# Kernel tuning notes

Measured on AMD Instinct MI355X. Metric: run time of the kernel, lower is better.

Reference implementation:

```python
import math
import jax, jax.numpy as jnp
from jax import lax
import numpy as np

D_MODEL = 1024
BATCH = 2
SEQ = 8192
DEPTH = 2

NORM_EPS = 1e-6
MASK_VALUE = -1e30
D_FF = 2816
N_BRANCHES = 4
BRANCH_WIDTH = 512

HG_HEADS = 4
HG_KDIM = 128
HG_VDIM = BRANCH_WIDTH // HG_HEADS
HG_CHUNK = 64

S5_GROUP = 16
S5_GROUPS = BRANCH_WIDTH // S5_GROUP
S5_STATE = 64
S5_DT_MIN = 1e-3
S5_DT_MAX = 1e-1

CONV_CH = BRANCH_WIDTH
CONV_WIDTH = 31

ATT_HEAD_DIM = 128
ATT_CONFIGS = ((128, 1), (512, 4), (2048, 16))
ATT_GROUPS = len(ATT_CONFIGS)
ATT_HEADS_PER_GROUP = BRANCH_WIDTH // ATT_HEAD_DIM
ATT_HEADS = ATT_GROUPS * ATT_HEADS_PER_GROUP
ATT_QBLOCK = 128
ROPE_THETA = 500000.0
ROPE_DIM = ATT_HEAD_DIM // 4

IN_SPLITS = (HG_HEADS * HG_KDIM, HG_HEADS * HG_KDIM, HG_HEADS * HG_VDIM, HG_HEADS * HG_VDIM,
             BRANCH_WIDTH, 2 * CONV_CH, 3 * ATT_HEADS * ATT_HEAD_DIM, N_BRANCHES * D_MODEL)
IN_WIDTH = int(sum(IN_SPLITS))
IN_SPLIT_POINTS = tuple(int(v) for v in np.cumsum(IN_SPLITS)[:-1])


def _rmsnorm(x, gain):
    xf = x.astype(jnp.float32)
    y = xf * lax.rsqrt(jnp.mean(xf * xf, axis=-1, keepdims=True) + NORM_EPS)
    return (y * gain.astype(jnp.float32)).astype(x.dtype)


def _layernorm(x, gain, bias):
    xf = x.astype(jnp.float32)
    xc = xf - jnp.mean(xf, axis=-1, keepdims=True)
    var = jnp.mean(xc * xc, axis=-1, keepdims=True)
    y = xc * lax.rsqrt(var + NORM_EPS) * gain.astype(jnp.float32) + bias.astype(jnp.float32)
    return y.astype(x.dtype)


def _swiglu(x, w_gate, w_up, w_down):
    return (jax.nn.silu(x @ w_gate) * (x @ w_up)) @ w_down


def _hgrn2(q, f, i, g, lb, gnorm):
    f32 = jnp.float32
    Bsz, L, _ = q.shape
    n_chunks = L // HG_CHUNK
    f = f.astype(f32)
    lb = lb.astype(f32)
    qf = jax.nn.silu(q.astype(f32)) * (HG_KDIM ** -0.5)
    kf = (1.0 - lb) * jax.nn.sigmoid(-f)
    logf = jnp.log(lb + (1.0 - lb) * jax.nn.sigmoid(f))

    def heads(t, d):
        return t.reshape(Bsz, n_chunks, HG_CHUNK, HG_HEADS, d).transpose(1, 0, 3, 2, 4)

    qs, ks, gs = heads(qf, HG_KDIM), heads(kf, HG_KDIM), heads(logf, HG_KDIM)
    vs = heads(i.astype(f32), HG_VDIM)
    causal = jnp.tril(jnp.ones((HG_CHUNK, HG_CHUNK), dtype=bool))[:, :, None]

    def chunk_step(state, inp):
        qc, kc, vc, gc = inp
        b = jnp.cumsum(gc, axis=2)
        o_inter = jnp.einsum('bhck,bhkv->bhcv', qc * jnp.exp(b), state)
        rel = b[:, :, :, None, :] - b[:, :, None, :, :]
        decay = jnp.where(causal, jnp.exp(jnp.minimum(rel, 0.0)), 0.0)
        att = jnp.einsum('bhtk,bhsk,bhtsk->bhts', qc, kc, decay)
        o_intra = jnp.einsum('bhts,bhsv->bhtv', att, vc)
        b_last = b[:, :, -1:, :]
        new_state = jnp.exp(b_last[:, :, 0, :])[..., None] * state + jnp.einsum(
            'bhsk,bhsv->bhkv', kc * jnp.exp(b_last - b), vc)
        return new_state, o_inter + o_intra

    s0 = jnp.zeros((Bsz, HG_HEADS, HG_KDIM, HG_VDIM), f32)
    _, o = lax.scan(chunk_step, s0, (qs, ks, vs, gs))
    o = o.transpose(1, 0, 3, 2, 4).reshape(Bsz, L, HG_HEADS, HG_VDIM)
    o = o * lax.rsqrt(jnp.mean(o * o, axis=-1, keepdims=True) + NORM_EPS)
    o = o * gnorm.astype(f32).reshape(HG_HEADS, HG_VDIM)
    o = o.reshape(Bsz, L, HG_HEADS * HG_VDIM) * jax.nn.silu(g.astype(f32))
    return o.astype(q.dtype)


def _s5(u, a_re, a_im, log_dt, b_re, b_im, c_re, c_im, d_skip, w_glu):
    f32 = jnp.float32
    Bsz, L, _ = u.shape
    uf = u.astype(f32)
    a_re = a_re.astype(f32)
    a_im = a_im.astype(f32)
    b_re, b_im, c_re, c_im = (t.astype(f32) for t in (b_re, b_im, c_re, c_im))
    dt = jnp.exp(log_dt.astype(f32))[:, None]
    mag = jnp.exp(a_re * dt)
    ab_re = mag * jnp.cos(a_im * dt)
    ab_im = mag * jnp.sin(a_im * dt)
    den = a_re * a_re + a_im * a_im
    zr = ((ab_re - 1.0) * a_re + ab_im * a_im) / den
    zi = (ab_im * a_re - (ab_re - 1.0) * a_im) / den
    bb_re = zr[..., None] * b_re - zi[..., None] * b_im
    bb_im = zr[..., None] * b_im + zi[..., None] * b_re
    ug = uf.reshape(Bsz, L, S5_GROUPS, S5_GROUP)
    bu_re = jnp.einsum('blgc,gpc->blgp', ug, bb_re)
    bu_im = jnp.einsum('blgc,gpc->blgp', ug, bb_im)
    abar_re = jnp.broadcast_to(ab_re, bu_re.shape)
    abar_im = jnp.broadcast_to(ab_im, bu_im.shape)

    def combine(e1, e2):
        a1r, a1i, b1r, b1i = e1
        a2r, a2i, b2r, b2i = e2
        return (a2r * a1r - a2i * a1i, a2r * a1i + a2i * a1r,
                a2r * b1r - a2i * b1i + b2r, a2r * b1i + a2i * b1r + b2i)

    _, _, xr, xi = lax.associative_scan(combine, (abar_re, abar_im, bu_re, bu_im), axis=1)
    y = jnp.einsum('blgp,gcp->blgc', xr, c_re) - jnp.einsum('blgp,gcp->blgc', xi, c_im)
    y = y.reshape(Bsz, L, BRANCH_WIDTH) + d_skip.astype(f32) * uf
    z = jax.nn.gelu(y)
    za, zg = jnp.split(z @ w_glu.astype(f32), 2, axis=-1)
    return (za * jax.nn.sigmoid(zg)).astype(u.dtype)


def _conformer_conv(u, conv_w, conv_b, ln_g, ln_b):
    a, b = jnp.split(u, 2, axis=-1)
    z = a * jax.nn.sigmoid(b)
    z = lax.conv_general_dilated(
        z, conv_w[:, None, :].astype(z.dtype), window_strides=(1,),
        padding=((CONV_WIDTH - 1, 0),), dimension_numbers=('NWC', 'WIO', 'NWC'),
        feature_group_count=CONV_CH) + conv_b
    z = _layernorm(z, ln_g, ln_b)
    return jax.nn.silu(z)


def _partial_rope(x, positions):
    half = ROPE_DIM // 2
    inv_freq = ROPE_THETA ** (-jnp.arange(half, dtype=jnp.float32) / half)
    ang = positions.astype(jnp.float32)[..., None] * inv_freq
    cos = jnp.cos(ang)[:, :, None, :]
    sin = jnp.sin(ang)[:, :, None, :]
    xr = x[..., :ROPE_DIM].astype(jnp.float32)
    x1, x2 = xr[..., :half], xr[..., half:]
    rot = jnp.concatenate([x1 * cos - x2 * sin, x2 * cos + x1 * sin], axis=-1)
    return jnp.concatenate([rot.astype(x.dtype), x[..., ROPE_DIM:]], axis=-1)


def _strided_window_attention(q, k, v, window, dilation):
    f32 = jnp.float32
    Bsz, L, H, Dh = q.shape
    span = window // dilation
    n_sub = L // dilation
    nb = -(-n_sub // ATT_QBLOCK)
    pad = nb * ATT_QBLOCK - n_sub

    def gather(t):
        t = t.reshape(Bsz, n_sub, dilation, H, Dh).transpose(0, 2, 3, 1, 4)
        t = jnp.pad(t, ((0, 0), (0, 0), (0, 0), (0, pad), (0, 0)))
        return t.reshape(Bsz, dilation, H, nb, ATT_QBLOCK, Dh)

    def with_prev(t):
        prev = jnp.pad(t, ((0, 0), (0, 0), (0, 0), (1, 0), (0, 0), (0, 0)))[:, :, :, :-1]
        return jnp.concatenate([prev, t], axis=4)

    qb = gather(q)
    kk = with_prev(gather(k))
    vv = with_prev(gather(v))
    s = jnp.einsum('brhnqe,brhnke->brhnqk', qb, kk,
                   preferred_element_type=f32) * (Dh ** -0.5)
    qi = jnp.arange(ATT_QBLOCK)[:, None]
    kj = jnp.arange(2 * ATT_QBLOCK)[None, :]
    rel = ATT_QBLOCK + qi - kj
    band = (rel >= 0) & (rel <= span)
    not_first = jnp.arange(nb)[:, None, None] > 0
    valid = band[None] & (not_first | (kj[None] >= ATT_QBLOCK))
    s = jnp.where(valid, s, MASK_VALUE)
    lse = jax.nn.logsumexp(s, axis=-1)
    p = jnp.where(valid, jnp.exp(s - lse[..., None]), 0.0)
    o = jnp.einsum('brhnqk,brhnke->brhnqe', p, vv.astype(f32))
    o = o.reshape(Bsz, dilation, H, nb * ATT_QBLOCK, Dh)[:, :, :, :n_sub]
    o = o.transpose(0, 3, 1, 2, 4).reshape(Bsz, L, H, Dh)
    lse = lse.reshape(Bsz, dilation, H, nb * ATT_QBLOCK)[:, :, :, :n_sub]
    lse = lse.transpose(0, 3, 1, 2).reshape(Bsz, L, H)
    return o, lse


def _dilated_attention(qkv, positions):
    Bsz, L, _ = qkv.shape
    qkv = qkv.reshape(Bsz, L, 3, ATT_HEADS, ATT_HEAD_DIM)
    q = _partial_rope(qkv[:, :, 0], positions)
    k = _partial_rope(qkv[:, :, 1], positions)
    v = qkv[:, :, 2]
    outs, lses = [], []
    for gi, (window, dilation) in enumerate(ATT_CONFIGS):
        sl = slice(gi * ATT_HEADS_PER_GROUP, (gi + 1) * ATT_HEADS_PER_GROUP)
        o, lse = _strided_window_attention(q[:, :, sl], k[:, :, sl], v[:, :, sl], window, dilation)
        outs.append(o)
        lses.append(lse)
    w = jax.nn.softmax(jnp.stack(lses, axis=0), axis=0)
    out = jnp.sum(w[..., None] * jnp.stack(outs, axis=0), axis=0)
    return out.reshape(Bsz, L, ATT_HEADS_PER_GROUP * ATT_HEAD_DIM).astype(qkv.dtype)


def setup_inputs(seed: int = 0) -> dict:
    key = jax.random.key(seed)
    ks = iter(jax.random.split(key, 48))
    f32 = jnp.float32

    def nrm(shape, scale):
        return scale * jax.random.normal(next(ks), shape, f32)

    def gain(shape):
        return 1.0 + nrm(shape, 0.01)

    x = jax.random.normal(next(ks), (BATCH, SEQ, D_MODEL), f32)
    offsets = jax.random.randint(next(ks), (BATCH, 1), 0, 4096)
    positions = (offsets + jnp.arange(SEQ)[None, :]).astype(jnp.int32)
    a_im_base = jnp.pi * jnp.arange(S5_STATE, dtype=f32)
    return {
        'x': x,
        'positions': positions,
        'ffn1_norm': gain((DEPTH, D_MODEL)),
        'ffn1_w_gate': nrm((DEPTH, D_MODEL, D_FF), D_MODEL ** -0.5),
        'ffn1_w_up': nrm((DEPTH, D_MODEL, D_FF), D_MODEL ** -0.5),
        'ffn1_w_down': nrm((DEPTH, D_FF, D_MODEL), D_FF ** -0.5),
        'mix_norm': gain((DEPTH, D_MODEL)),
        'w_in': nrm((DEPTH, D_MODEL, IN_WIDTH), D_MODEL ** -0.5),
        'hg_lb_logits': nrm((DEPTH, HG_HEADS * HG_KDIM), 0.1),
        'hg_gnorm': gain((DEPTH, HG_HEADS * HG_VDIM)),
        's5_a_re': -0.5 + nrm((DEPTH, S5_GROUPS, S5_STATE), 0.01),
        's5_a_im': a_im_base + nrm((DEPTH, S5_GROUPS, S5_STATE), 0.01),
        's5_log_dt': jax.random.uniform(next(ks), (DEPTH, S5_GROUPS), f32,
                                        math.log(S5_DT_MIN), math.log(S5_DT_MAX)),
        's5_b_re': nrm((DEPTH, S5_GROUPS, S5_STATE, S5_GROUP), (2 * S5_GROUP) ** -0.5),
        's5_b_im': nrm((DEPTH, S5_GROUPS, S5_STATE, S5_GROUP), (2 * S5_GROUP) ** -0.5),
        's5_c_re': nrm((DEPTH, S5_GROUPS, S5_GROUP, S5_STATE), (2 * S5_STATE) ** -0.5),
        's5_c_im': nrm((DEPTH, S5_GROUPS, S5_GROUP, S5_STATE), (2 * S5_STATE) ** -0.5),
        's5_d': nrm((DEPTH, BRANCH_WIDTH), 1.0),
        's5_w_glu': nrm((DEPTH, BRANCH_WIDTH, 2 * BRANCH_WIDTH), BRANCH_WIDTH ** -0.5),
# ... rest of the reference not shown
```

## Files before the change

### kernel.hip

```cpp
#include <hip/hip_runtime.h>
#include <hip/hip_cooperative_groups.h>
#include <cstdio>
#include <cstdint>
namespace cg = cooperative_groups;

#define LAS __attribute__((address_space(3)))
typedef unsigned short bf16_t;
typedef short bf16x8 __attribute__((ext_vector_type(8)));
typedef float f32x4 __attribute__((ext_vector_type(4)));
typedef float f32x2 __attribute__((ext_vector_type(2)));
typedef unsigned u32x4 __attribute__((ext_vector_type(4)));
typedef unsigned u32x2 __attribute__((ext_vector_type(2)));

constexpr int BATCH = 2, SEQ = 8192, TOK = BATCH * SEQ, DM = 1024, DFF = 2816, NLAYER = 2, INW = 12288;
constexpr float NORM_EPS = 1e-6f;

__device__ __forceinline__ unsigned f2bf(float f) { unsigned u = __builtin_bit_cast(unsigned, f); return (u + 0x7fffu + ((u >> 16) & 1u)) >> 16; }
__device__ __forceinline__ float bf2f(unsigned b) { return __builtin_bit_cast(float, b << 16); }
__device__ __forceinline__ unsigned pk2(float lo, float hi) { return f2bf(lo) | (f2bf(hi) << 16); }
__device__ __forceinline__ float bflo(unsigned w) { return __builtin_bit_cast(float, w << 16); }
__device__ __forceinline__ float bfhi(unsigned w) { return __builtin_bit_cast(float, w & 0xffff0000u); }
__device__ __forceinline__ float sigm(float x) { return 1.f / (1.f + __expf(-x)); }
__device__ __forceinline__ float siluf(float x) { return x / (1.f + __expf(-x)); }
__device__ __forceinline__ float gelu_tanh(float x) { const float y = 0.7978845608028654f * (x + 0.044715f * x * x * x); const float t = 1.f - 2.f / (1.f + __expf(2.f * y)); return 0.5f * x * (1.f + t); }
__device__ __forceinline__ float wave_sum(float v) {
#pragma unroll
    for (int o = 1; o < 64; o <<= 1) v += __shfl_xor(v, o);
    return v;
}
#define LDS_WAIT() asm volatile("s_waitcnt lgkmcnt(0)" ::: "memory")

namespace pg8 {
#define PG8_LAS __attribute__((address_space(3)))
constexpr int BM = 256, BK = 64, HALF = 128, HTB = HALF * BK * 2  , STAGE_BYTES = 8 * HTB, NXCD = 8, WGM = 8;

__host__ __device__ __forceinline__ int lds_byte(int r, int c) { const int st = (r >> 4) * 2 + (c >> 5), rr = r & 15, cc = c & 31, ob = rr * 64 + cc * 2; return st * 1024 + (ob ^ (((ob >> 9) & 1) << 5)); }
__host__ __device__ __forceinline__ void stage_rc(int b, int& R, int& C) { const int st = b / 1024, sb = b % 1024, swz = sb ^ (((sb >> 9) & 1) << 5); R = (st >> 1) * 16 + swz / 64; C = (st & 1) * 32 + (swz % 64) / 2; }
__host__ __device__ __forceinline__ int perm32(int rho) { const int n = rho >> 4, i = rho & 15; return 8 * (i >> 2) + 4 * n + (i & 3); }

struct Unit { int pm, pn, grp; size_t aoff, boff; };
struct Gemm { const bf16_t* A; const bf16_t* Bt; int lda, ldb, K; };

struct StaticOrder {
    int nM, nN, nwg, G, c, lda, ldb;
    __device__ __forceinline__ void init(int M, int N, int G_, int c_, int lda_, int ldb_) { nM = M / BM; nN = N / BM; nwg = nM * nN; G = G_; c = c_; lda = lda_; ldb = ldb_; }
    __device__ __forceinline__ bool next(int i, Unit& u) const {
        const long L = (long)i * G + c; if (L >= nwg) return false;
        int wgid = (int)L; { const int q = nwg / NXCD, r = nwg % NXCD, xcd = wgid % NXCD, off = wgid / NXCD; wgid = (xcd < r ? xcd * (q + 1) : r * (q + 1) + (xcd - r) * q) + off; }
        const int nig = WGM * nN, gid = wgid / nig, fm = gid * WGM, gsz = (nM - fm) < WGM ? (nM - fm) : WGM;
        u.pm = fm + ((wgid % nig) % gsz); u.pn = (wgid % nig) / gsz; u.grp = 0;
        u.aoff = (size_t)u.pm * 256 * lda * 2; u.boff = (size_t)u.pn * 256 * ldb * 2; return true;
    }
    __device__ __forceinline__ void a_ready(const Unit&) const {}
    __device__ __forceinline__ void done(const Unit&) const {}
};
struct BranchOrder {
    StaticOrder so;
    __device__ __forceinline__ void init(int G_, int c_) { so.init(TOK, 1024, G_, c_, 512, 512); }
    __device__ __forceinline__ bool next(int i, Unit& u) const {
        const long L = (long)i * so.G + so.c; if (L >= 1024) return false;
        const int k = (int)(L >> 8); StaticOrder s2 = so; s2.G = 256; s2.c = (int)(L & 255);
        if (!s2.next(0, u)) return false;
        u.grp = k; u.aoff += (size_t)k * TOK * 512 * 2; u.boff += (size_t)k * 1024 * 512 * 2; return true;
    }
    __device__ __forceinline__ void a_ready(const Unit&) const {}
    __device__ __forceinline__ void done(const Unit&) const {}
};
struct S5eOrder {
    int G, c;
    __device__ __forceinline__ bool next(int i, Unit& u) const {
        const long L = (long)i * G + c; if (L >= 64) return false;
        const int g = (int)L >> 1, pm = (int)L & 1; u.pm = pm; u.pn = 0; u.grp = g;
        u.aoff = ((size_t)(g * 512 + pm * 256) * 640 + 128) * 2; u.boff = (size_t)g * 256 * 512 * 2; return true;
    }
    __device__ __forceinline__ void a_ready(const Unit&) const {}
    __device__ __forceinline__ void done(const Unit&) const {}
};
struct S5mOrder {
    int G, c;
    __device__ __forceinline__ bool next(int i, Unit& u) const {
        const long L = (long)i * G + c; if (L >= 128) return false;
        const int g = (int)L >> 2, pm = ((int)L >> 1) & 1, pn = (int)L & 1; u.pm = pm; u.pn = pn; u.grp = g;
        u.aoff = (size_t)(g * 512 + pm * 256) * 640 * 2; u.boff = (size_t)(g * 512 + pn * 256) * 640 * 2; return true;
    }
    __device__ __forceinline__ void a_ready(const Unit&) const {}
    __device__ __forceinline__ void done(const Unit&) const {}
};

typedef __bf16 bf16x2_t __attribute__((ext_vector_type(2)));
__device__ __forceinline__ unsigned cvt_pk_bf16(float lo, float hi) { const f32x2 v = {lo, hi}; const bf16x2_t b = __builtin_convertvector(v, bf16x2_t); return __builtin_bit_cast(unsigned, b); }
__device__ __forceinline__ u32x4 pack8(const f32x4& v0, const f32x4& v1) { u32x4 w; w.x = cvt_pk_bf16(v0[0], v0[1]); w.y = cvt_pk_bf16(v0[2], v0[3]); w.z = cvt_pk_bf16(v1[0], v1[1]); w.w = cvt_pk_bf16(v1[2], v1[3]); return w; }

template <int MODE> struct EpiGated {
    static constexpr bool PERM = true, AFTER_DRAIN = false;
    bf16_t* O; int ldo; const float* ssq;
    __device__ __forceinline__ void operator()(const f32x4 (&acc)[2][2][4][2], const Unit& u, int wr, int wc, int fr, int fq) const {
        const int row0 = u.pm * BM + wr * 64 + fr, col0 = u.pn * 128 + wc * 32 + 8 * fq;
#pragma unroll
        for (int ai = 0; ai < 2; ++ai)
#pragma unroll
            for (int m = 0; m < 4; ++m) { const int row = row0 + ai * HALF + m * 16; bf16_t* rowp = O + (size_t)row * ldo + col0;
                const float rs = ssq ? rsqrtf(ssq[row] * (1.f / DM) + NORM_EPS) : 1.f;
                f32x4 v[2];
#pragma unroll
                for (int n = 0; n < 2; ++n)
#pragma unroll
// ... 21 lines not shown
                asm volatile("" ::: "memory"); }
    }
};
struct EpiC1 {
    static constexpr bool PERM = true, AFTER_DRAIN = false;
    bf16_t* hq; bf16_t* s5A; bf16_t* convin; const float* ssq;
    __device__ __forceinline__ void operator()(const f32x4 (&acc)[2][2][4][2], const Unit& u, int wr, int wc, int fr, int fq) const {
        const int pn = u.pn, rowb = u.pm * BM + wr * 64 + fr, cl = wc * 32 + 8 * fq;
        bf16_t* p0; int sAI, sM1, sM0, sBJ;
        if (pn < 8) { p0 = hq + (size_t)(pn >> 1) * TOK * 512 + (size_t)rowb * 512 + (pn & 1) * 256 + cl; sAI = 128 * 512; sM1 = 32 * 512; sM0 = 16 * 512; sBJ = 128; }
        else if (pn < 10) { const int c5 = (pn - 8) * 256 + cl, g = c5 >> 4, ch = c5 & 15;
            p0 = s5A + ((size_t)(g * 512 + u.pm * 8 + 2 * wr) * 640 + 128 + fr * 16 + ch); sAI = 4 * 640; sM1 = 640; sM0 = 256; sBJ = 8 * 512 * 640; }
        else { p0 = convin + (size_t)rowb * 1024 + (pn - 10) * 256 + cl; sAI = 128 * 1024; sM1 = 32 * 1024; sM0 = 16 * 1024; sBJ = 128; }
#pragma unroll
        for (int ai = 0; ai < 2; ++ai)
#pragma unroll
            for (int m = 0; m < 4; ++m) { const float rs = rsqrtf(ssq[rowb + ai * HALF + m * 16] * (1.f / DM) + NORM_EPS);
#pragma unroll
                for (int bj = 0; bj < 2; ++bj)
                    *(u32x4*)(p0 + (size_t)(ai * sAI + (m >> 1) * sM1 + (m & 1) * sM0 + bj * sBJ)) = pack8(acc[ai][bj][m][0] * rs, acc[ai][bj][m][1] * rs);
                asm volatile("" ::: "memory"); }
    }
};
struct EpiC2 {
    static constexpr bool PERM = true, AFTER_DRAIN = false;
    bf16_t* qkv; const float* ssq;
    __device__ __forceinline__ void operator()(const f32x4 (&acc)[2][2][4][2], const Unit& u, int wr, int wc, int fr, int fq) const {
        const int which = u.pn / 6, hp = u.pn % 6, rowt = u.pm * BM, b = rowt >> 13, t0 = (rowt & 8191) + wr * 64 + fr;
        bf16_t* p0 = qkv + ((size_t)(which * 24 + b * 12 + 2 * hp) * SEQ + t0) * 128 + wc * 32 + 8 * fq;
#pragma unroll
        for (int ai = 0; ai < 2; ++ai)
#pragma unroll
            for (int m = 0; m < 4; ++m) { const float rs = rsqrtf(ssq[rowt + wr * 64 + fr + ai * HALF + m * 16] * (1.f / DM) + NORM_EPS);
#pragma unroll
                for (int bj = 0; bj < 2; ++bj)
                    *(u32x4*)(p0 + (size_t)bj * SEQ * 128 + (size_t)(ai * HALF + m * 16) * 128) = pack8(acc[ai][bj][m][0] * rs, acc[ai][bj][m][1] * rs);
                asm volatile("" ::: "memory"); }
    }
};
struct EpiS5e {
    static constexpr bool PERM = false, AFTER_DRAIN = false;
    float* E;
    __device__ __forceinline__ void operator()(const f32x4 (&acc)[2][2][4][2], const Unit& u, int wr, int wc, int fr, int fq) const {
        const int row0 = u.pm * BM + wr * 64 + fr, col0 = wc * 32 + 4 * fq;
#pragma unroll
        for (int ai = 0; ai < 2; ++ai)
#pragma unroll
            for (int m = 0; m < 4; ++m) { float* rowp = E + (size_t)(u.grp * 512 + row0 + ai * HALF + m * 16) * 128 + col0;
#pragma unroll
                for (int n = 0; n < 2; ++n) *(f32x4*)(rowp + n * 16) = acc[ai][0][m][n]; }
    }
};
struct EpiS5m {
    static constexpr bool PERM = true, AFTER_DRAIN = false;
    const bf16_t* s5A; const float* dskip; bf16_t* Z;
    __device__ __forceinline__ void operator()(const f32x4 (&acc)[2][2][4][2], const Unit& u, int wr, int wc, int fr, int fq) const {
        const int g = u.grp, chunk0 = u.pm * BM + wr * 64 + fr, c0 = 8 * (fq & 1), t0 = u.pn * 16 + 2 * wc + (fq >> 1);
        const f32x4 d0 = *(const f32x4*)(dskip + g * 16 + c0), d1 = *(const f32x4*)(dskip + g * 16 + c0 + 4);
        const bf16_t* up = s5A + (size_t)(g * 512 + chunk0) * 640 + 128 + t0 * 16 + c0;
// ... 171 lines not shown

constexpr size_t MiB = 1u << 20;
constexpr size_t WS_CTL = 0;
constexpr size_t WS_SSQ = 64 * 1024;
constexpr size_t WS_ROPE = 1 * MiB;
constexpr size_t WS_LSE = 3 * MiB;
constexpr size_t WS_HGD = 4 * MiB;
constexpr size_t WS_A32 = WS_HGD + 768 * 1024;
constexpr size_t WS_S5E = 5 * MiB;
constexpr size_t WS_W = 13 * MiB;
constexpr size_t W_GU1 = WS_W, W_D1 = W_GU1 + 11 * MiB, W_GU2 = W_D1 + 11 * MiB / 2, W_D2 = W_GU2 + 11 * MiB;
constexpr size_t W_C1 = WS_W + 33 * MiB, W_C2 = W_C1 + 7 * MiB, W_GATE = W_C2 + 9 * MiB, W_BR = W_GATE + 8 * MiB, W_OUT = W_BR + 4 * MiB, W_GLU = W_OUT + 2 * MiB;
constexpr size_t W_S5M = W_GLU + 1 * MiB, W_S5E = W_S5M + 20 * MiB;
constexpr size_t WS_XN = 105 * MiB;
constexpr size_t WS_Y = 137 * MiB;
constexpr size_t WS_MERGED = 201 * MiB;
constexpr size_t WS_R = 233 * MiB;
constexpr size_t R_HQ = WS_R, R_S5A = WS_R + 64 * MiB, R_CONV = WS_R + 84 * MiB, R_HST = WS_R + 116 * MiB;
constexpr size_t R_QKV = WS_R, R_HBUF = WS_R, R_BALL = WS_R;
constexpr size_t WS_END = 381 * MiB;
static_assert(W_S5E + 8 * MiB <= WS_XN && W_D2 + 11 * MiB / 2 <= W_C1, "weight map");
constexpr size_t QKV_WHICH = (size_t)24 * SEQ * 128;

constexpr int LDS_BYTES = 151552;
constexpr int NWAVES = 8, NTHREADS = 512;
constexpr int XB_LDS_OFF = 151040;

struct Args { const float* in[30]; float* out; unsigned char* ws; int ph_lo, ph_hi; };

struct Ctx {
    LAS unsigned char* lds; int tid, lane, wave, G, bid, zo;
    const float* const* in; float* out; unsigned char* ws;
};
#define INP(c, k) ((c).in[(k) + (c).zo])

template <int MT, int NT, int KT>
__device__ __forceinline__ void wave_mma(f32x4 (&acc)[MT][NT], const LAS bf16_t* A, int lda, const LAS bf16_t* Bt, int ldb, int lane) {
    const int r = lane & 15, q = lane >> 4;
#pragma unroll
    for (int kk = 0; kk < KT; ++kk) {
        bf16x8 a[MT], b[NT];
#pragma unroll
        for (int mt = 0; mt < MT; ++mt) a[mt] = *(const LAS bf16x8*)(A + (mt * 16 + r) * lda + kk * 32 + q * 8);
#pragma unroll
        for (int nt = 0; nt < NT; ++nt) b[nt] = *(const LAS bf16x8*)(Bt + (nt * 16 + r) * ldb + kk * 32 + q * 8);
#pragma unroll
        for (int mt = 0; mt < MT; ++mt)
#pragma unroll
            for (int nt = 0; nt < NT; ++nt) acc[mt][nt] = __builtin_amdgcn_mfma_f32_16x16x32_bf16(a[mt], b[nt], acc[mt][nt], 0, 0, 0);
// ... 413 lines not shown
            *(u32x4*)yp = (u32x4){ow[0], ow[1], ow[2], ow[3]}; *(u32x4*)(yp + 8) = (u32x4){ow[4], ow[5], ow[6], ow[7]};
        }
        __syncthreads();
    }
}

__device__ __forceinline__ void phase_s5scan(const Ctx& c) {
    const int idx = c.bid * NTHREADS + c.tid;
    if (idx >= 4096) return;
    const int b = idx >> 11, g = (idx >> 6) & 31, p = idx & 63;
    const float* a32 = (const float*)(c.ws + WS_A32) + (g * 64 + p) * 2; const float ar = a32[0], ai = a32[1];
    bf16_t* s5A = (bf16_t*)(c.ws + R_S5A); const float* E = (const float*)(c.ws + WS_S5E);
    float xr = 0.f, xi = 0.f;
    for (int n0 = 0; n0 < 256; n0 += 32) {
        float er[32], ei[32];
#pragma unroll
        for (int i = 0; i < 32; ++i) { const size_t row = (size_t)g * 512 + b * 256 + n0 + i; er[i] = E[row * 128 + p]; ei[i] = E[row * 128 + 64 + p]; }
#pragma unroll
        for (int i = 0; i < 32; ++i) { const size_t row = (size_t)g * 512 + b * 256 + n0 + i; s5A[row * 640 + p] = (bf16_t)f2bf(xr); s5A[row * 640 + 64 + p] = (bf16_t)f2bf(xi);
            const float nr = ar * xr - ai * xi + er[i], ni = ar * xi + ai * xr + ei[i]; xr = nr; xi = ni; }
    }
}

constexpr int AT_K = 17408, AT_VT = 69632, AT_S = 120832;
static_assert(AT_S + 32 * 196 * 4 <= LDS_BYTES, "attention LDS map");
__device__ __forceinline__ float wave_max(float v) {
#pragma unroll
    for (int o = 1; o < 64; o <<= 1) v = fmaxf(v, __shfl_xor(v, o));
    return v;
}
__device__ __forceinline__ void attn_stage_rope(LAS bf16_t* dst, const bf16_t* src, const f32x2* rope_b, int first, int nrows, int sh, int res, int tid) {
    for (int id = tid; id < nrows * 16; id += NTHREADS) {
        const int row = id >> 4, cc = id & 15, idx = first + row; u32x4 v = (u32x4){0u, 0u, 0u, 0u};
        if (idx >= 0) { const int tok = (idx << sh) + res; const bf16_t* rp = src + (size_t)tok * 128;
            v = *(const u32x4*)(rp + cc * 8);
            if (cc < 4) { const u32x4 pv = *(const u32x4*)(rp + (cc ^ 2) * 8); const f32x4* cs = (const f32x4*)(rope_b + (size_t)tok * 16 + 8 * (cc & 1));
                const unsigned vw[4] = {v.x, v.y, v.z, v.w}, pw[4] = {pv.x, pv.y, pv.z, pv.w}; unsigned ow[4];
#pragma unroll
                for (int e = 0; e < 4; ++e) { const f32x4 t = cs[e];
                    const float x0 = bflo(vw[e]), x1 = bfhi(vw[e]), y0 = bflo(pw[e]), y1 = bfhi(pw[e]);
                    float o0, o1;
                    if (cc < 2) { o0 = x0 * t[0] - y0 * t[1]; o1 = x1 * t[2] - y1 * t[3]; }
                    else        { o0 = x0 * t[0] + y0 * t[1]; o1 = x1 * t[2] + y1 * t[3]; }
                    ow[e] = pk2(o0, o1); }
                v = (u32x4){ow[0], ow[1], ow[2], ow[3]}; } }
        *(LAS u32x4*)(dst + row * 136 + cc * 8) = v; }
}
__device__ __forceinline__ void phase_attn(const Ctx& c) {
    LAS bf16_t* Qs = (LAS bf16_t*)c.lds; LAS bf16_t* Ks = (LAS bf16_t*)(c.lds + AT_K); LAS bf16_t* Vt = (LAS bf16_t*)(c.lds + AT_VT); LAS float* S = (LAS float*)(c.lds + AT_S);
    bf16_t* qkv = (bf16_t*)(c.ws + R_QKV); float* lse = (float*)(c.ws + WS_LSE); const f32x2* rope = (const f32x2*)(c.ws + WS_ROPE);
    const int r = c.lane & 15, q = c.lane >> 4, w = c.wave;
    for (int unit = c.bid; unit < 3072; unit += c.G) {
        const int bh = unit >> 7, u7 = unit & 127, b = bh / 12, h = bh % 12, sh = 2 * (h >> 2), per = 128 >> sh, res = u7 / per, jb = u7 % per;
        const int i0 = 64 * jb, j0 = i0 - 128;
        bf16_t* qb = qkv + (size_t)bh * SEQ * 128; const bf16_t* kb = qkv + QKV_WHICH + (size_t)bh * SEQ * 128; const bf16_t* vb = qkv + 2 * QKV_WHICH + (size_t)bh * SEQ * 128;
        const f32x2* rope_b = rope + (size_t)b * SEQ * 16;
        attn_stage_rope(Qs, qb, rope_b, i0, 64, sh, res, c.tid);
        attn_stage_rope(Ks, kb, rope_b, j0, 192, sh, res, c.tid);
#pragma unroll
        for (int ps = 0; ps < 3; ++ps)
#pragma unroll
            for (int hf = 0; hf < 2; ++hf) { const int kk = ps * 64 + c.lane, cc = w + 8 * hf, idx = j0 + kk; u32x4 v = (u32x4){0u, 0u, 0u, 0u};
                if (idx >= 0) v = *(const u32x4*)(vb + (size_t)((idx << sh) + res) * 128 + cc * 8);
                const unsigned vw[4] = {v.x, v.y, v.z, v.w};
#pragma unroll
                for (int e = 0; e < 4; ++e) { Vt[(cc * 8 + 2 * e) * 200 + kk] = (bf16_t)(vw[e] & 0xffffu); Vt[(cc * 8 + 2 * e + 1) * 200 + kk] = (bf16_t)(vw[e] >> 16); } }
        __syncthreads();
#pragma unroll 1
        for (int hq = 0; hq < 2; ++hq) {
            {
                f32x4 a3[1][3];
#pragma unroll
                for (int nt = 0; nt < 3; ++nt) a3[0][nt] = (f32x4){0.f, 0.f, 0.f, 0.f};
                wave_mma<1, 3, 4>(a3, Qs + (32 * hq + 16 * (w & 1)) * 136, 136, Ks + (48 * (w >> 1)) * 136, 136, c.lane);
#pragma unroll
                for (int nt = 0; nt < 3; ++nt)
#pragma unroll
                    for (int j = 0; j < 4; ++j) { const int t = 16 * (w & 1) + 4 * q + j, kk = 48 * (w >> 1) + nt * 16 + r, i = i0 + 32 * hq + t, jn = j0 + kk;
                        const bool ok = (jn >= 0) && (jn <= i) && (i - jn <= 128);
                        S[t * 196 + kk] = ok ? a3[0][nt][j] * 0.08838834764831845f : -1e30f; }
            }
            __syncthreads();
#pragma unroll
            for (int rr = 0; rr < 4; ++rr) { const int t = 4 * w + rr; LAS float* sr = S + t * 196;
                const float s0 = sr[c.lane], s1 = sr[64 + c.lane], s2 = sr[128 + c.lane];
                const float m = wave_max(fmaxf(s0, fmaxf(s1, s2)));
                const float e0 = __expf(s0 - m), e1 = __expf(s1 - m), e2 = __expf(s2 - m);
                const float sum = wave_sum(e0 + e1 + e2), inv = 1.f / sum;
                LAS bf16_t* pr = (LAS bf16_t*)sr;
                pr[c.lane] = (bf16_t)f2bf(e0 * inv); pr[64 + c.lane] = (bf16_t)f2bf(e1 * inv); pr[128 + c.lane] = (bf16_t)f2bf(e2 * inv);
                if (c.lane == 0) lse[(size_t)bh * SEQ + (((i0 + 32 * hq + t) << sh) + res)] = m + logf(sum); }
            __syncthreads();
            {
                f32x4 a2[1][2] = {{(f32x4){0.f, 0.f, 0.f, 0.f}, (f32x4){0.f, 0.f, 0.f, 0.f}}};
                wave_mma<1, 2, 6>(a2, (LAS bf16_t*)S + (16 * (w & 1)) * 392, 392, Vt + (32 * (w >> 1)) * 200, 200, c.lane);
#pragma unroll
                for (int nt = 0; nt < 2; ++nt)
#pragma unroll
                    for (int j = 0; j < 4; ++j) { const int t = 16 * (w & 1) + 4 * q + j, dim = 32 * (w >> 1) + nt * 16 + r, tok = ((i0 + 32 * hq + t) << sh) + res;
                        qb[(size_t)tok * 128 + dim] = (bf16_t)f2bf(a2[0][nt][j]); }
            }
            __syncthreads();
        }
    }
}
__device__ __forceinline__ void phase_attn_merge(const Ctx& c) {
    const bf16_t* qkv = (const bf16_t*)(c.ws + R_QKV); const float* lse = (const float*)(c.ws + WS_LSE); bf16_t* yd = (bf16_t*)(c.ws + WS_Y) + (size_t)3 * TOK * 512;
    for (int id = c.bid * NTHREADS + c.tid; id < TOK * 64; id += c.G * NTHREADS) {
        const int row = id >> 6, hp = (id >> 4) & 3, cc = id & 15, b = row >> 13, t = row & 8191;
        float lw[3]; u32x4 ov[3];
#pragma unroll
        for (int g = 0; g < 3; ++g) { const int bh = b * 12 + g * 4 + hp; lw[g] = lse[(size_t)bh * SEQ + t]; ov[g] = *(const u32x4*)(qkv + ((size_t)bh * SEQ + t) * 128 + cc * 8); }
        const float m = fmaxf(lw[0], fmaxf(lw[1], lw[2])); float e[3], s = 0.f;
#pragma unroll
        for (int g = 0; g < 3; ++g) { e[g] = __expf(lw[g] - m); s += e[g]; }
        const float inv = 1.f / s; float o[8];
#pragma unroll
        for (int i = 0; i < 8; ++i) o[i] = 0.f;
#pragma unroll
        for (int g = 0; g < 3; ++g) { const float wg = e[g] * inv; const unsigned vw[4] = {ov[g].x, ov[g].y, ov[g].z, ov[g].w};
#pragma unroll
            for (int i = 0; i < 4; ++i) { o[2 * i] += wg * bflo(vw[i]); o[2 * i + 1] += wg * bfhi(vw[i]); } }
        *(u32x4*)(yd + (size_t)row * 512 + hp * 128 + cc * 8) = (u32x4){pk2(o[0], o[1]), pk2(o[2], o[3]), pk2(o[4], o[5]), pk2(o[6], o[7])};
    }
}

#ifndef MK_REP
#define MK_REP -1
#endif
constexpr int PH_PER_LAYER = 15, PH_SEQ = PH_PER_LAYER + (MK_REP >= 0 ? 1 : 0), N_PHASES = NLAYER * PH_SEQ + 1;
#ifndef MK_MASK
#define MK_MASK 0xFFFFF
#endif
#ifndef MK_CG_SYNC
#define MK_CG_SYNC 0
// ... 22 lines not shown
        { int z_ = 0; asm volatile("" : "+s"(z_)); c.zo = z_; c.ws = args.ws + z_; c.out = args.out + z_; }
        unsigned char* ws = c.ws;
        bf16_t* XN = (bf16_t*)(ws + WS_XN); bf16_t* Y = (bf16_t*)(ws + WS_Y); bf16_t* MERGED = (bf16_t*)(ws + WS_MERGED); bf16_t* Z = MERGED;
        bf16_t* HBUF = (bf16_t*)(ws + R_HBUF); bf16_t* BALL = (bf16_t*)(ws + R_BALL); bf16_t* S5A = (bf16_t*)(ws + R_S5A);
        float* SSQ = (float*)(ws + WS_SSQ);
        float* ssq_b = SSQ + (size_t)(3 * l) * TOK; float* ssq_c = ssq_b + TOK; float* ssq_d = ssq_c + TOK;
        const float* ssq_a = (l == 0) ? SSQ + (size_t)6 * TOK : SSQ + (size_t)(3 * l - 1) * TOK;
        if (ph == N_PHASES - 1) { phase_final_norm(c, c.out, INP(c, 29), SSQ + (size_t)(3 * NLAYER - 1) * TOK); }
        else switch (p) {
        case 0: phase_wprep(c, l); if (l == 0) phase_norm_in(c, INP(c, 0), XN, SSQ + (size_t)6 * TOK); break;
        case 1: run_gemm(c, XN, DM, (const bf16_t*)(ws + W_GU1), DM, DM, 2 * DFF, pg8::EpiGated<0>{HBUF, DFF, ssq_a}); break;
        case 13: run_gemm(c, XN, DM, (const bf16_t*)(ws + W_GU2), DM, DM, 2 * DFF, pg8::EpiGated<0>{HBUF, DFF, ssq_c}); break;
        case 2: run_gemm(c, HBUF, DFF, (const bf16_t*)(ws + W_D1), DFF, DFF, DM, pg8::EpiResid{l == 0 ? INP(c, 0) : c.out, c.out, 0.5f, XN, ssq_b}); break;
        case 14: run_gemm(c, HBUF, DFF, (const bf16_t*)(ws + W_D2), DFF, DFF, DM, pg8::EpiResid{c.out, c.out, 0.5f, XN, ssq_d}); break;
        case 3: run_gemm(c, XN, DM, (const bf16_t*)(ws + W_C1), DM, DM, 3584, pg8::EpiC1{(bf16_t*)(ws + R_HQ), S5A, (bf16_t*)(ws + R_CONV), ssq_b}); break;
        case 4: { pg8::Gemm g{S5A, (const bf16_t*)(ws + W_S5E), 640, 512, 512}; pg8::S5eOrder S{c.G, c.bid};
                  pg8::gemm_phase<pg8::EpiS5e, pg8::S5eOrder, true, true>(c.lds, g, S, pg8::EpiS5e{(float*)(ws + WS_S5E)}, c.tid);
                  phase_hg1(c, l); phase_conv(c, l); } break;
        case 5: phase_hg2(c); phase_s5scan(c); break;
        case 6: { pg8::Gemm g{S5A, (const bf16_t*)(ws + W_S5M), 640, 640, 640}; pg8::S5mOrder S{c.G, c.bid};
                  pg8::gemm_phase<pg8::EpiS5m, pg8::S5mOrder, true, true>(c.lds, g, S, pg8::EpiS5m{S5A, INP(c, 17) + l * 512, Z}, c.tid);
                  phase_hg3(c, l); } break;
        case 7: run_gemm(c, Z, 512, (const bf16_t*)(ws + W_GLU), 512, 512, 1024, pg8::EpiGated<1>{Y + (size_t)TOK * 512, 512, nullptr});
                run_gemm(c, XN, DM, (const bf16_t*)(ws + W_C2), DM, DM, 4608, pg8::EpiC2{(bf16_t*)(ws + R_QKV), ssq_b}); break;
        case 8: phase_attn(c); break;
        case 9: phase_attn_merge(c); break;
        case 10: { pg8::Gemm g{Y, (const bf16_t*)(ws + W_BR), 512, 512, 512}; pg8::BranchOrder S; S.init(c.G, c.bid);
                   pg8::gemm_phase<pg8::EpiBranch, pg8::BranchOrder, true, true>(c.lds, g, S, pg8::EpiBranch{BALL}, c.tid); } break;
        case 11: run_gemm(c, XN, DM, (const bf16_t*)(ws + W_GATE), DM, DM, 4096, pg8::EpiGateMerge{BALL, MERGED, ssq_b}); break;
        case 12: run_gemm(c, MERGED, DM, (const bf16_t*)(ws + W_OUT), DM, DM, DM, pg8::EpiResid{c.out, c.out, 1.0f, XN, ssq_c}); break;
        }
        if (ph + 1 < args.ph_hi) {
#if MK_CG_SYNC
            __syncthreads(); cg::this_grid().sync();
#else
            xcd_barrier(bar);
#endif
        }
    }
}

extern "C" void kernel_launch(void* const* d_in, const int* in_sizes, int n_in, void* d_out, int out_size, void* d_ws, size_t ws_size, hipStream_t stream) {
    static int grid = 0;
    if (grid == 0) {
        if (n_in != 30 || in_sizes[0] != TOK * DM || out_size != TOK * DM || ws_size < WS_END) {
            fprintf(stderr, "kernel_launch: unexpected problem: n_in %d, in0 %d, out %d, ws %zu (need %zu)\n", n_in, n_in > 0 ? in_sizes[0] : -1, out_size, ws_size, (size_t)WS_END); grid = -1; return; }
        int dev = 0, cus = 0, per_cu = 0;
        if (hipGetDevice(&dev) != hipSuccess || hipDeviceGetAttribute(&cus, hipDeviceAttributeMultiprocessorCount, dev) != hipSuccess) { fprintf(stderr, "kernel_launch: device query failed\n"); grid = -1; return; }
// ... 19 lines not shown
```

Baseline: 3.445 ms.

## Restructure dilated attention with dilation-permuted QKV layout and transposed V

The Q/K projection epilogue now applies rotary embedding and the query scale, and writes Q and K in a dilation-permuted position order so each dilated group is contiguous. V is computed by a separate GEMM with swapped operands, which emits V transposed per head and puts the RMSNorm scale into the attention step. The attention phase becomes a register-resident flash-style kernel with 128-query units, so it no longer does rope staging, strided gathers or an LDS score buffer. The cost is a more complex epilogue with cross-lane shuffles, a larger LDS allocation, and a V GEMM whose work is unevenly split across blocks (a second pass runs on only 128 blocks).

```diff
diff --git a/kernel.hip b/kernel.hip
--- a/kernel.hip
+++ b/kernel.hip
@@ -38,7 +38,7 @@
 __host__ __device__ __forceinline__ void stage_rc(int b, int& R, int& C) { const int st = b / 1024, sb = b % 1024, swz = sb ^ (((sb >> 9) & 1) << 5); R = (st >> 1) * 16 + swz / 64; C = (st & 1) * 32 + (swz % 64) / 2; }
 __host__ __device__ __forceinline__ int perm32(int rho) { const int n = rho >> 4, i = rho & 15; return 8 * (i >> 2) + 4 * n + (i & 3); }
 
-struct Unit { int pm, pn, grp; size_t aoff, boff; };
+struct Unit { int pm, pn, grp, aux; size_t aoff, boff; };
 struct Gemm { const bf16_t* A; const bf16_t* Bt; int lda, ldb, K; };
 
 struct StaticOrder {
@@ -48,7 +48,7 @@
         const long L = (long)i * G + c; if (L >= nwg) return false;
         int wgid = (int)L; { const int q = nwg / NXCD, r = nwg % NXCD, xcd = wgid % NXCD, off = wgid / NXCD; wgid = (xcd < r ? xcd * (q + 1) : r * (q + 1) + (xcd - r) * q) + off; }
         const int nig = WGM * nN, gid = wgid / nig, fm = gid * WGM, gsz = (nM - fm) < WGM ? (nM - fm) : WGM;
-        u.pm = fm + ((wgid % nig) % gsz); u.pn = (wgid % nig) / gsz; u.grp = 0;
+        u.pm = fm + ((wgid % nig) % gsz); u.pn = (wgid % nig) / gsz; u.grp = 0; u.aux = 0;
         u.aoff = (size_t)u.pm * 256 * lda * 2; u.boff = (size_t)u.pn * 256 * ldb * 2; return true;
     }
     __device__ __forceinline__ void a_ready(const Unit&) const {}
@@ -70,7 +70,7 @@
     int G, c;
     __device__ __forceinline__ bool next(int i, Unit& u) const {
         const long L = (long)i * G + c; if (L >= 64) return false;
-        const int g = (int)L >> 1, pm = (int)L & 1; u.pm = pm; u.pn = 0; u.grp = g;
+        const int g = (int)L >> 1, pm = (int)L & 1; u.pm = pm; u.pn = 0; u.grp = g; u.aux = 0;
         u.aoff = ((size_t)(g * 512 + pm * 256) * 640 + 128) * 2; u.boff = (size_t)g * 256 * 512 * 2; return true;
     }
     __device__ __forceinline__ void a_ready(const Unit&) const {}
@@ -80,8 +80,20 @@
     int G, c;
     __device__ __forceinline__ bool next(int i, Unit& u) const {
         const long L = (long)i * G + c; if (L >= 128) return false;
-        const int g = (int)L >> 2, pm = ((int)L >> 1) & 1, pn = (int)L & 1; u.pm = pm; u.pn = pn; u.grp = g;
+        const int g = (int)L >> 2, pm = ((int)L >> 1) & 1, pn = (int)L & 1; u.pm = pm; u.pn = pn; u.grp = g; u.aux = 0;
         u.aoff = (size_t)(g * 512 + pm * 256) * 640 * 2; u.boff = (size_t)(g * 512 + pn * 256) * 640 * 2; return true;
+    }
+    __device__ __forceinline__ void a_ready(const Unit&) const {}
+    __device__ __forceinline__ void done(const Unit&) const {}
+};
+
+struct VtOrder {
+    int gi, idx;
+    __device__ __forceinline__ bool next(int i, Unit& u) const {
+        if (i > 0 || idx < 0) return false;
+        const int sh = 2 * gi, pm = idx & 1, rest = idx >> 1, b = rest >> 5, r5 = rest & 31, pos0 = r5 * 256, res = pos0 >> (13 - sh), idx0 = pos0 & ((8192 >> sh) - 1), tok0 = (idx0 << sh) + res;
+        u.pm = pm; u.pn = r5; u.grp = gi | (b << 2); u.aux = pos0;
+        u.aoff = (size_t)(3072 + gi * 512 + pm * 256) * 1024 * 2; u.boff = (size_t)(b * SEQ + tok0) * 1024 * 2; return true;
     }
     __device__ __forceinline__ void a_ready(const Unit&) const {}
     __device__ __forceinline__ void done(const Unit&) const {}
@@ -149,19 +161,49 @@
                 asm volatile("" ::: "memory"); }
     }
 };
-struct EpiC2 {
+struct EpiQK {
     static constexpr bool PERM = true, AFTER_DRAIN = false;
-    bf16_t* qkv; const float* ssq;
+    bf16_t* qkv; const float* ssq; const f32x2* rope;
     __device__ __forceinline__ void operator()(const f32x4 (&acc)[2][2][4][2], const Unit& u, int wr, int wc, int fr, int fq) const {
         const int which = u.pn / 6, hp = u.pn % 6, rowt = u.pm * BM, b = rowt >> 13, t0 = (rowt & 8191) + wr * 64 + fr;
-        bf16_t* p0 = qkv + ((size_t)(which * 24 + b * 12 + 2 * hp) * SEQ + t0) * 128 + wc * 32 + 8 * fq;
+        const float qs = which == 0 ? 0.08838834764831845f : 1.f;
 #pragma unroll
         for (int ai = 0; ai < 2; ++ai)
 #pragma unroll
-            for (int m = 0; m < 4; ++m) { const float rs = rsqrtf(ssq[rowt + wr * 64 + fr + ai * HALF + m * 16] * (1.f / DM) + NORM_EPS);
+            for (int m = 0; m < 4; ++m) { const int t = t0 + ai * HALF + m * 16; const float rs = rsqrtf(ssq[b * SEQ + t] * (1.f / DM) + NORM_EPS) * qs;
+                f32x4 cs[4];
+                if (wc == 0) { const f32x4* cp = (const f32x4*)(rope + (size_t)(b * SEQ + t) * 16 + 8 * (fq & 1));
+#pragma unroll
+                    for (int e = 0; e < 4; ++e) cs[e] = cp[e]; }
+#pragma unroll
+                for (int bj = 0; bj < 2; ++bj) { const int head = 2 * hp + bj, sh = 2 * (head >> 2), pos = ((t & ((1 << sh) - 1)) << (13 - sh)) + (t >> sh);
+                    f32x4 v0 = acc[ai][bj][m][0] * rs, v1 = acc[ai][bj][m][1] * rs;
+                    if (wc == 0) {
+                        f32x4 p0, p1;
+#pragma unroll
+                        for (int j = 0; j < 4; ++j) { p0[j] = __shfl_xor(v0[j], 32); p1[j] = __shfl_xor(v1[j], 32); }
+                        const float sg = fq < 2 ? -1.f : 1.f;
+                        v0[0] = v0[0] * cs[0][0] + sg * p0[0] * cs[0][1]; v0[1] = v0[1] * cs[0][2] + sg * p0[1] * cs[0][3];
+                        v0[2] = v0[2] * cs[1][0] + sg * p0[2] * cs[1][1]; v0[3] = v0[3] * cs[1][2] + sg * p0[3] * cs[1][3];
+                        v1[0] = v1[0] * cs[2][0] + sg * p1[0] * cs[2][1]; v1[1] = v1[1] * cs[2][2] + sg * p1[1] * cs[2][3];
+                        v1[2] = v1[2] * cs[3][0] + sg * p1[2] * cs[3][1]; v1[3] = v1[3] * cs[3][2] + sg * p1[3] * cs[3][3]; }
+                    *(u32x4*)(qkv + ((size_t)(which * 24 + b * 12 + head) * SEQ + pos) * 128 + wc * 32 + 8 * fq) = pack8(v0, v1); }
+                asm volatile("" ::: "memory"); }
+    }
+};
+struct EpiVt {
+    static constexpr bool PERM = true, AFTER_DRAIN = false;
+    bf16_t* vt;
+    __device__ __forceinline__ void operator()(const f32x4 (&acc)[2][2][4][2], const Unit& u, int wr, int wc, int fr, int fq) const {
+        const int gi = u.grp & 3, b = u.grp >> 2;
+        bf16_t* p0 = vt + ((size_t)(b * 12 + 4 * gi + 2 * u.pm) * 128 + wr * 64 + fr) * SEQ + u.aux + wc * 32 + 8 * fq;
+#pragma unroll
+        for (int ai = 0; ai < 2; ++ai)
+#pragma unroll
+            for (int m = 0; m < 4; ++m) {
 #pragma unroll
                 for (int bj = 0; bj < 2; ++bj)
-                    *(u32x4*)(p0 + (size_t)bj * SEQ * 128 + (size_t)(ai * HALF + m * 16) * 128) = pack8(acc[ai][bj][m][0] * rs, acc[ai][bj][m][1] * rs);
+                    *(u32x4*)(p0 + (size_t)(ai * HALF + m * 16) * SEQ + bj * HALF) = pack8(acc[ai][bj][m][0], acc[ai][bj][m][1]);
                 asm volatile("" ::: "memory"); }
     }
 };
@@ -379,9 +421,9 @@
 static_assert(W_S5E + 8 * MiB <= WS_XN && W_D2 + 11 * MiB / 2 <= W_C1, "weight map");
 constexpr size_t QKV_WHICH = (size_t)24 * SEQ * 128;
 
-constexpr int LDS_BYTES = 151552;
+constexpr int LDS_BYTES = 163840;
 constexpr int NWAVES = 8, NTHREADS = 512;
-constexpr int XB_LDS_OFF = 151040;
+constexpr int XB_LDS_OFF = 163328;
 
 struct Args { const float* in[30]; float* out; unsigned char* ws; int ph_lo, ph_hi; };
 
@@ -841,86 +883,68 @@
     }
 }
 
-constexpr int AT_K = 17408, AT_VT = 69632, AT_S = 120832;
-static_assert(AT_S + 32 * 196 * 4 <= LDS_BYTES, "attention LDS map");
-__device__ __forceinline__ float wave_max(float v) {
-#pragma unroll
-    for (int o = 1; o < 64; o <<= 1) v = fmaxf(v, __shfl_xor(v, o));
-    return v;
-}
-__device__ __forceinline__ void attn_stage_rope(LAS bf16_t* dst, const bf16_t* src, const f32x2* rope_b, int first, int nrows, int sh, int res, int tid) {
-    for (int id = tid; id < nrows * 16; id += NTHREADS) {
-        const int row = id >> 4, cc = id & 15, idx = first + row; u32x4 v = (u32x4){0u, 0u, 0u, 0u};
-        if (idx >= 0) { const int tok = (idx << sh) + res; const bf16_t* rp = src + (size_t)tok * 128;
-            v = *(const u32x4*)(rp + cc * 8);
-            if (cc < 4) { const u32x4 pv = *(const u32x4*)(rp + (cc ^ 2) * 8); const f32x4* cs = (const f32x4*)(rope_b + (size_t)tok * 16 + 8 * (cc & 1));
-                const unsigned vw[4] = {v.x, v.y, v.z, v.w}, pw[4] = {pv.x, pv.y, pv.z, pv.w}; unsigned ow[4];
-#pragma unroll
-                for (int e = 0; e < 4; ++e) { const f32x4 t = cs[e];
-                    const float x0 = bflo(vw[e]), x1 = bfhi(vw[e]), y0 = bflo(pw[e]), y1 = bfhi(pw[e]);
-                    float o0, o1;
-                    if (cc < 2) { o0 = x0 * t[0] - y0 * t[1]; o1 = x1 * t[2] - y1 * t[3]; }
-                    else        { o0 = x0 * t[0] + y0 * t[1]; o1 = x1 * t[2] + y1 * t[3]; }
-                    ow[e] = pk2(o0, o1); }
-                v = (u32x4){ow[0], ow[1], ow[2], ow[3]}; } }
-        *(LAS u32x4*)(dst + row * 136 + cc * 8) = v; }
-}
-__device__ __forceinline__ void phase_attn(const Ctx& c) {
-    LAS bf16_t* Qs = (LAS bf16_t*)c.lds; LAS bf16_t* Ks = (LAS bf16_t*)(c.lds + AT_K); LAS bf16_t* Vt = (LAS bf16_t*)(c.lds + AT_VT); LAS float* S = (LAS float*)(c.lds + AT_S);
-    bf16_t* qkv = (bf16_t*)(c.ws + R_QKV); float* lse = (float*)(c.ws + WS_LSE); const f32x2* rope = (const f32x2*)(c.ws + WS_ROPE);
-    const int r = c.lane & 15, q = c.lane >> 4, w = c.wave;
-    for (int unit = c.bid; unit < 3072; unit += c.G) {
-        const int bh = unit >> 7, u7 = unit & 127, b = bh / 12, h = bh % 12, sh = 2 * (h >> 2), per = 128 >> sh, res = u7 / per, jb = u7 % per;
-        const int i0 = 64 * jb, j0 = i0 - 128;
+constexpr int AT_VT = 256 * 136 * 2, AT_P = AT_VT + 128 * 264 * 2, AT_RS = AT_P + 8 * 16 * 72 * 2;
+static_assert(AT_RS + 256 * 4 <= XB_LDS_OFF, "attention LDS map");
+__device__ __forceinline__ void phase_attn(const Ctx& c, const float* ssq) {
+    LAS bf16_t* Ks = (LAS bf16_t*)c.lds; LAS bf16_t* Vts = (LAS bf16_t*)(c.lds + AT_VT); LAS bf16_t* Pw = (LAS bf16_t*)(c.lds + AT_P) + c.wave * (16 * 72); LAS float* rsL = (LAS float*)(c.lds + AT_RS);
+    bf16_t* qkv = (bf16_t*)(c.ws + R_QKV); float* lse = (float*)(c.ws + WS_LSE);
+    const int r = c.lane & 15, q4 = c.lane >> 4, w = c.wave;
+    for (int unit = c.bid; unit < 1536; unit += c.G) {
+        const int bh = unit >> 6, pos0 = (unit & 63) * 128, b = bh / 12, h = bh % 12, sh = 2 * (h >> 2), res = pos0 >> (13 - sh), i0 = pos0 & ((8192 >> sh) - 1);
         bf16_t* qb = qkv + (size_t)bh * SEQ * 128; const bf16_t* kb = qkv + QKV_WHICH + (size_t)bh * SEQ * 128; const bf16_t* vb = qkv + 2 * QKV_WHICH + (size_t)bh * SEQ * 128;
-        const f32x2* rope_b = rope + (size_t)b * SEQ * 16;
-        attn_stage_rope(Qs, qb, rope_b, i0, 64, sh, res, c.tid);
-        attn_stage_rope(Ks, kb, rope_b, j0, 192, sh, res, c.tid);
-#pragma unroll
-        for (int ps = 0; ps < 3; ++ps)
-#pragma unroll
-            for (int hf = 0; hf < 2; ++hf) { const int kk = ps * 64 + c.lane, cc = w + 8 * hf, idx = j0 + kk; u32x4 v = (u32x4){0u, 0u, 0u, 0u};
-                if (idx >= 0) v = *(const u32x4*)(vb + (size_t)((idx << sh) + res) * 128 + cc * 8);
-                const unsigned vw[4] = {v.x, v.y, v.z, v.w};
-#pragma unroll
-                for (int e = 0; e < 4; ++e) { Vt[(cc * 8 + 2 * e) * 200 + kk] = (bf16_t)(vw[e] & 0xffffu); Vt[(cc * 8 + 2 * e + 1) * 200 + kk] = (bf16_t)(vw[e] >> 16); } }
-        __syncthreads();
-#pragma unroll 1
-        for (int hq = 0; hq < 2; ++hq) {
-            {
-                f32x4 a3[1][3];
-#pragma unroll
-                for (int nt = 0; nt < 3; ++nt) a3[0][nt] = (f32x4){0.f, 0.f, 0.f, 0.f};
-                wave_mma<1, 3, 4>(a3, Qs + (32 * hq + 16 * (w & 1)) * 136, 136, Ks + (48 * (w >> 1)) * 136, 136, c.lane);
-#pragma unroll
-                for (int nt = 0; nt < 3; ++nt)
-#pragma unroll
-                    for (int j = 0; j < 4; ++j) { const int t = 16 * (w & 1) + 4 * q + j, kk = 48 * (w >> 1) + nt * 16 + r, i = i0 + 32 * hq + t, jn = j0 + kk;
-                        const bool ok = (jn >= 0) && (jn <= i) && (i - jn <= 128);
-                        S[t * 196 + kk] = ok ? a3[0][nt][j] * 0.08838834764831845f : -1e30f; }
-            }
-            __syncthreads();
-#pragma unroll
-            for (int rr = 0; rr < 4; ++rr) { const int t = 4 * w + rr; LAS float* sr = S + t * 196;
-                const float s0 = sr[c.lane], s1 = sr[64 + c.lane], s2 = sr[128 + c.lane];
-                const float m = wave_max(fmaxf(s0, fmaxf(s1, s2)));
-                const float e0 = __expf(s0 - m), e1 = __expf(s1 - m), e2 = __expf(s2 - m);
-                const float sum = wave_sum(e0 + e1 + e2), inv = 1.f / sum;
-                LAS bf16_t* pr = (LAS bf16_t*)sr;
-                pr[c.lane] = (bf16_t)f2bf(e0 * inv); pr[64 + c.lane] = (bf16_t)f2bf(e1 * inv); pr[128 + c.lane] = (bf16_t)f2bf(e2 * inv);
-                if (c.lane == 0) lse[(size_t)bh * SEQ + (((i0 + 32 * hq + t) << sh) + res)] = m + logf(sum); }
-            __syncthreads();
-            {
-                f32x4 a2[1][2] = {{(f32x4){0.f, 0.f, 0.f, 0.f}, (f32x4){0.f, 0.f, 0.f, 0.f}}};
-                wave_mma<1, 2, 6>(a2, (LAS bf16_t*)S + (16 * (w & 1)) * 392, 392, Vt + (32 * (w >> 1)) * 200, 200, c.lane);
-#pragma unroll
-                for (int nt = 0; nt < 2; ++nt)
-#pragma unroll
-                    for (int j = 0; j < 4; ++j) { const int t = 16 * (w & 1) + 4 * q + j, dim = 32 * (w >> 1) + nt * 16 + r, tok = ((i0 + 32 * hq + t) << sh) + res;
-                        qb[(size_t)tok * 128 + dim] = (bf16_t)f2bf(a2[0][nt][j]); }
-            }
-            __syncthreads();
-        }
+        bf16x8 qf[4];
+#pragma unroll
+        for (int kk = 0; kk < 4; ++kk) qf[kk] = *(const bf16x8*)(qb + (size_t)(pos0 + 16 * w + r) * 128 + kk * 32 + q4 * 8);
+        {
+            u32x4 kv[8], vv[8];
+#pragma unroll
+            for (int i = 0; i < 8; ++i) { const int id = c.tid + NTHREADS * i; kv[i] = *(const u32x4*)(kb + ((long)pos0 - 128 + (id >> 4)) * 128 + (id & 15) * 8); }
+#pragma unroll
+            for (int i = 0; i < 8; ++i) { const int id = c.tid + NTHREADS * i; vv[i] = *(const u32x4*)(vb + (long)(id >> 5) * SEQ + pos0 - 128 + (id & 31) * 8); }
+#pragma unroll
+            for (int i = 0; i < 8; ++i) { const int id = c.tid + NTHREADS * i; *(LAS u32x4*)(Ks + (id >> 4) * 136 + (id & 15) * 8) = kv[i]; }
+#pragma unroll
+            for (int i = 0; i < 8; ++i) { const int id = c.tid + NTHREADS * i; *(LAS u32x4*)(Vts + (id >> 5) * 264 + (id & 31) * 8) = vv[i]; }
+            if (c.tid < 256) { const int j = i0 - 128 + c.tid; rsL[c.tid] = j >= 0 ? rsqrtf(ssq[b * SEQ + (j << sh) + res] * (1.f / DM) + NORM_EPS) : 0.f; }
+        }
+        __syncthreads();
+        f32x4 s[16];
+#pragma unroll
+        for (int nt = 0; nt < 16; ++nt) s[nt] = (f32x4){0.f, 0.f, 0.f, 0.f};
+#pragma unroll
+        for (int kk = 0; kk < 4; ++kk)
+#pragma unroll
+            for (int nt = 0; nt < 16; ++nt) { const bf16x8 kf = *(const LAS bf16x8*)(Ks + (nt * 16 + r) * 136 + kk * 32 + q4 * 8); s[nt] = __builtin_amdgcn_mfma_f32_16x16x32_bf16(qf[kk], kf, s[nt], 0, 0, 0); }
+        float mx[4];
+#pragma unroll
+        for (int j = 0; j < 4; ++j) { const int qi = 16 * w + 4 * q4 + j; float m = -1e30f;
+#pragma unroll
+            for (int nt = 0; nt < 16; ++nt) { const int kk = nt * 16 + r; const bool ok = (kk >= qi) && (kk <= qi + 128) && (i0 > 0 || kk >= 128); const float v = ok ? s[nt][j] : -1e30f; s[nt][j] = v; m = fmaxf(m, v); }
+            m = fmaxf(m, __shfl_xor(m, 1)); m = fmaxf(m, __shfl_xor(m, 2)); m = fmaxf(m, __shfl_xor(m, 4)); m = fmaxf(m, __shfl_xor(m, 8)); mx[j] = m; }
+        float ls[4] = {0.f, 0.f, 0.f, 0.f};
+        f32x4 o[8];
+#pragma unroll
+        for (int dt = 0; dt < 8; ++dt) o[dt] = (f32x4){0.f, 0.f, 0.f, 0.f};
+#pragma unroll
+        for (int kq = 0; kq < 4; ++kq) {
+#pragma unroll
+            for (int n4 = 0; n4 < 4; ++n4) { const int nt = 4 * kq + n4; const float rk = rsL[nt * 16 + r];
+#pragma unroll
+                for (int j = 0; j < 4; ++j) { const float p = __expf(s[nt][j] - mx[j]); ls[j] += p; Pw[(4 * q4 + j) * 72 + n4 * 16 + r] = (bf16_t)(pg8::cvt_pk_bf16(p * rk, 0.f) & 0xffffu); } }
+            asm volatile("s_waitcnt lgkmcnt(0)" ::: "memory");
+#pragma unroll
+            for (int k2 = 0; k2 < 2; ++k2) { const bf16x8 pf = *(const LAS bf16x8*)(Pw + r * 72 + k2 * 32 + q4 * 8);
+#pragma unroll
+                for (int dt = 0; dt < 8; ++dt) { const bf16x8 vf = *(const LAS bf16x8*)(Vts + (dt * 16 + r) * 264 + kq * 64 + k2 * 32 + q4 * 8); o[dt] = __builtin_amdgcn_mfma_f32_16x16x32_bf16(pf, vf, o[dt], 0, 0, 0); } }
+            asm volatile("s_waitcnt lgkmcnt(0)" ::: "memory");
+        }
+#pragma unroll
+        for (int j = 0; j < 4; ++j) { float l = ls[j]; l += __shfl_xor(l, 1); l += __shfl_xor(l, 2); l += __shfl_xor(l, 4); l += __shfl_xor(l, 8);
+            const int row = pos0 + 16 * w + 4 * q4 + j; if (r == 0) lse[(size_t)bh * SEQ + row] = mx[j] + __logf(l);
+            const float inv = 1.f / l;
+#pragma unroll
+            for (int dt = 0; dt < 8; ++dt) qb[(size_t)row * 128 + dt * 16 + r] = (bf16_t)(pg8::cvt_pk_bf16(o[dt][j] * inv, 0.f) & 0xffffu); }
+        __syncthreads();
     }
 }
 __device__ __forceinline__ void phase_attn_merge(const Ctx& c) {
@@ -929,7 +953,8 @@
         const int row = id >> 6, hp = (id >> 4) & 3, cc = id & 15, b = row >> 13, t = row & 8191;
         float lw[3]; u32x4 ov[3];
 #pragma unroll
-        for (int g = 0; g < 3; ++g) { const int bh = b * 12 + g * 4 + hp; lw[g] = lse[(size_t)bh * SEQ + t]; ov[g] = *(const u32x4*)(qkv + ((size_t)bh * SEQ + t) * 128 + cc * 8); }
+        for (int g = 0; g < 3; ++g) { const int bh = b * 12 + g * 4 + hp, sh = 2 * g, pos = ((t & ((1 << sh) - 1)) << (13 - sh)) + (t >> sh);
+            lw[g] = lse[(size_t)bh * SEQ + pos]; ov[g] = *(const u32x4*)(qkv + ((size_t)bh * SEQ + pos) * 128 + cc * 8); }
         const float m = fmaxf(lw[0], fmaxf(lw[1], lw[2])); float e[3], s = 0.f;
 #pragma unroll
         for (int g = 0; g < 3; ++g) { e[g] = __expf(lw[g] - m); s += e[g]; }
@@ -998,8 +1023,14 @@
                   pg8::gemm_phase<pg8::EpiS5m, pg8::S5mOrder, true, true>(c.lds, g, S, pg8::EpiS5m{S5A, INP(c, 17) + l * 512, Z}, c.tid);
                   phase_hg3(c, l); } break;
         case 7: run_gemm(c, Z, 512, (const bf16_t*)(ws + W_GLU), 512, 512, 1024, pg8::EpiGated<1>{Y + (size_t)TOK * 512, 512, nullptr});
-                run_gemm(c, XN, DM, (const bf16_t*)(ws + W_C2), DM, DM, 4608, pg8::EpiC2{(bf16_t*)(ws + R_QKV), ssq_b}); break;
-        case 8: phase_attn(c); break;
+                run_gemm(c, XN, DM, (const bf16_t*)(ws + W_C2), DM, DM, 3072, pg8::EpiQK{(bf16_t*)(ws + R_QKV), ssq_b, (const f32x2*)(ws + WS_ROPE)});
+                for (int pass = 0; pass < 2; ++pass) {
+                    const int gi = pass == 0 ? (c.bid >> 7) : 2, idx = pass == 0 ? (c.bid & 127) : (c.bid < 128 ? c.bid : -1);
+                    pg8::Gemm g{(const bf16_t*)(ws + W_C2), XN, DM, DM << (2 * gi), DM}; pg8::VtOrder S{gi, idx};
+                    int t_ = c.tid; asm volatile("" : "+v"(t_));
+                    pg8::gemm_phase<pg8::EpiVt, pg8::VtOrder, true, true>(c.lds, g, S, pg8::EpiVt{(bf16_t*)(ws + R_QKV) + 2 * QKV_WHICH}, t_); }
+                break;
+        case 8: phase_attn(c, ssq_b); break;
         case 9: phase_attn_merge(c); break;
         case 10: { pg8::Gemm g{Y, (const bf16_t*)(ws + W_BR), 512, 512, 512}; pg8::BranchOrder S; S.init(c.G, c.bid);
                    pg8::gemm_phase<pg8::EpiBranch, pg8::BranchOrder, true, true>(c.lds, g, S, pg8::EpiBranch{BALL}, c.tid); } break;
```

After: 3.241 ms. 1.06x faster.
